# Optimization experiments

Measured on AMD Instinct MI355X. Metric: run time of the kernel, lower is better.

The kernel has to match this reference:

```python
"""Hybrid bidirectional encoder block with parallel head groups (Hymba-style), applied to two request groups with shared weights.

Each layer is one pre-normalised, adaLN-conditioned mixer sub-layer. A single combined input projection feeds two parallel head groups:
  A: short gated convolution mixer (LFM2 / Hymba style), y_A = B * dwconv3(C * x_in) * silu(z_A)
  B: Conformer convolution module, y_B = swish(headnorm(dwconv31(GLU(v, g)))) * silu(z_B)
The group outputs are concatenated, passed through one output projection, scaled by the adaLN gate and added to the residual stream. A final RMSNorm follows the trunk.

Inputs:
  x_prompt (BATCH, SEQ, D_MODEL), x_sample (DEC_BATCH, DEC_SEQ, D_MODEL)
  c_prompt (BATCH, D_MODEL), c_sample (DEC_BATCH, D_MODEL)  per-sequence conditioning vectors
  weights stacked over DEPTH layers.
Outputs: (y_prompt (BATCH, SEQ, D_MODEL), y_sample (DEC_BATCH, DEC_SEQ, D_MODEL)).
"""
import jax, jax.numpy as jnp
from jax import lax

D_MODEL = 1024
BATCH = 8
SEQ = 8192
DEPTH = 1
DEC_BATCH = 32
DEC_SEQ = 2048

MIX_WIDTH = D_MODEL
W_A = MIX_WIDTH // 2
W_B = MIX_WIDTH - W_A
HEAD_DIM = 64
N_HEADS_B = W_B // HEAD_DIM
CONV_A = 3
CONV_B = 31
RMS_EPS = 1e-6
LN_EPS = 1e-5
IN_COLS = 4 * W_A + 3 * W_B
SPLITS = (W_A, 2 * W_A, 3 * W_A, 4 * W_A, 4 * W_A + W_B, 4 * W_A + 2 * W_B)


def rmsnorm(x, g):
    xf = x.astype(jnp.float32)
    y = xf * lax.rsqrt(jnp.mean(xf * xf, axis=-1, keepdims=True) + RMS_EPS)
    return (y * g.astype(jnp.float32)).astype(x.dtype)


def dwconv(x, w):
    k = w.shape[0]
    pad = k // 2
    return lax.conv_general_dilated(
        x, w[:, None, :].astype(x.dtype), window_strides=(1,), padding=[(pad, pad)],
        dimension_numbers=("NWC", "WIO", "NWC"), feature_group_count=x.shape[-1])


def head_layernorm(x, g, b):
    bsz, L, _ = x.shape
    xf = x.astype(jnp.float32).reshape(bsz, L, N_HEADS_B, HEAD_DIM)
    mu = jnp.mean(xf, axis=-1, keepdims=True)
    var = jnp.mean(jnp.square(xf - mu), axis=-1, keepdims=True)
    y = ((xf - mu) * lax.rsqrt(var + LN_EPS)).reshape(bsz, L, W_B)
    return (y * g.astype(jnp.float32) + b.astype(jnp.float32)).astype(x.dtype)


def mixer_layer(x, c, norm_g, w_ada, b_ada, w_in, conv_a_w, conv_b_w, conv_b_b, ln_g, ln_b, w_out):
    mod = jax.nn.silu(c) @ w_ada + b_ada
    shift, scale, gate = jnp.split(mod, 3, axis=-1)
    h = rmsnorm(x, norm_g) * (1.0 + scale[:, None, :]) + shift[:, None, :]
    p = h @ w_in
    a_in, a_b, a_c, a_z, b_v, b_g, b_z = jnp.split(p, SPLITS, axis=-1)
    y_a = a_b * dwconv(a_c * a_in, conv_a_w) * jax.nn.silu(a_z)
    u = b_v * jax.nn.sigmoid(b_g)
    u = dwconv(u, conv_b_w) + conv_b_b
    y_b = jax.nn.silu(head_layernorm(u, ln_g, ln_b)) * jax.nn.silu(b_z)
    y = jnp.concatenate([y_a, y_b], axis=-1) @ w_out
    return x + gate[:, None, :] * y


def run_trunk(x, c, norm_g, w_ada, b_ada, w_in, conv_a_w, conv_b_w, conv_b_b, ln_g, ln_b, w_out, final_g):
    for l in range(DEPTH):
        x = mixer_layer(x, c, norm_g[l], w_ada[l], b_ada[l], w_in[l], conv_a_w[l],
                        conv_b_w[l], conv_b_b[l], ln_g[l], ln_b[l], w_out[l])
    return rmsnorm(x, final_g)


def setup_inputs(seed: int = 0) -> dict:
    key = jax.random.key(seed)
    ks = jax.random.split(key, 16)
    f32 = jnp.float32
    D = D_MODEL
    x_prompt = jax.random.normal(ks[0], (BATCH, SEQ, D), f32)
    x_sample = jax.random.normal(ks[1], (DEC_BATCH, DEC_SEQ, D), f32)
    c_prompt = jax.random.normal(ks[2], (BATCH, D), f32)
    c_sample = jax.random.normal(ks[3], (DEC_BATCH, D), f32)
    norm_g = 1.0 + 0.02 * jax.random.normal(ks[4], (DEPTH, D), f32)
    w_ada = jax.random.normal(ks[5], (DEPTH, D, 3 * D), f32) * (D ** -0.5)
    b_ada = 0.02 * jax.random.normal(ks[6], (DEPTH, 3 * D), f32)
    w_in = jax.random.normal(ks[7], (DEPTH, D, IN_COLS), f32) * (D ** -0.5)
    conv_a_w = jax.random.normal(ks[8], (DEPTH, CONV_A, W_A), f32) * (CONV_A ** -0.5)
    conv_b_w = jax.random.normal(ks[9], (DEPTH, CONV_B, W_B), f32) * (CONV_B ** -0.5)
    conv_b_b = 0.02 * jax.random.normal(ks[10], (DEPTH, W_B), f32)
    ln_g = 1.0 + 0.02 * jax.random.normal(ks[11], (DEPTH, W_B), f32)
    ln_b = 0.02 * jax.random.normal(ks[12], (DEPTH, W_B), f32)
    w_out = jax.random.normal(ks[13], (DEPTH, MIX_WIDTH, D), f32) * (MIX_WIDTH ** -0.5)
    final_g = 1.0 + 0.02 * jax.random.normal(ks[14], (D,), f32)
    return {"x_prompt": x_prompt, "x_sample": x_sample, "c_prompt": c_prompt, "c_sample": c_sample,
            "norm_g": norm_g, "w_ada": w_ada, "b_ada": b_ada, "w_in": w_in,
            "conv_a_w": conv_a_w, "conv_b_w": conv_b_w, "conv_b_b": conv_b_b,
            "ln_g": ln_g, "ln_b": ln_b, "w_out": w_out, "final_g": final_g}


def reference(x_prompt, x_sample, c_prompt, c_sample, norm_g, w_ada, b_ada, w_in,
              conv_a_w, conv_b_w, conv_b_b, ln_g, ln_b, w_out, final_g):
    y_prompt = run_trunk(x_prompt, c_prompt, norm_g, w_ada, b_ada, w_in, conv_a_w,
                         conv_b_w, conv_b_b, ln_g, ln_b, w_out, final_g)
    y_sample = run_trunk(x_sample, c_sample, norm_g, w_ada, b_ada, w_in, conv_a_w,
                         conv_b_w, conv_b_b, ln_g, ln_b, w_out, final_g)
    return (y_prompt, y_sample)
```

## Files before the change

### kernel.hip

```cpp
#include <hip/hip_runtime.h>
#include <hip/hip_cooperative_groups.h>
#include <cstdio>
namespace cg = cooperative_groups;

#define LAS __attribute__((address_space(3)))
typedef unsigned short bf16_t;
typedef short bf16x8 __attribute__((ext_vector_type(8)));
typedef float f32x4 __attribute__((ext_vector_type(4)));
typedef float f32x2 __attribute__((ext_vector_type(2)));
typedef unsigned u32x4 __attribute__((ext_vector_type(4)));
typedef unsigned u32x2 __attribute__((ext_vector_type(2)));

constexpr int D = 1024, T_TOK = 131072, T_PROMPT = 65536, NB = 40, INC = 3584;
constexpr int BM = 256, BK = 64, HALF = 128, HTB = HALF * BK * 2, STAGE_BYTES = 8 * HTB, NXCD = 8, WGM = 8;
constexpr int LDS_BYTES = 139264;

constexpr size_t WS_BT1 = 0;
constexpr size_t WS_BT2 = WS_BT1 + (size_t)INC * D * 2;
constexpr size_t WS_MODP = WS_BT2 + (size_t)D * D * 2;
constexpr size_t WS_GATE = WS_MODP + (size_t)4 * NB * 3072 * 4;
constexpr size_t WS_H = WS_GATE + (size_t)NB * D * 4;
constexpr size_t WS_G = WS_H + (size_t)T_TOK * D * 2;
constexpr size_t WS_Y = WS_G + (size_t)T_TOK * 2048 * 2;
constexpr size_t WS_END = WS_Y + (size_t)T_TOK * D * 2;

struct Params {
    const float *xp, *xs, *cp, *cs, *norm_g, *w_ada, *b_ada, *w_in, *conv_a, *conv_b, *conv_bb, *ln_g, *ln_b, *w_out, *final_g;
    float* out; unsigned char* ws;
};

__device__ __forceinline__ unsigned pk_bf16(float lo, float hi) { unsigned r; asm("v_cvt_pk_bf16_f32 %0, %1, %2" : "=v"(r) : "v"(lo), "v"(hi)); return r; }
__device__ __forceinline__ f32x2 unpk_bf16(unsigned w) { f32x2 r; r.x = __uint_as_float(w << 16); r.y = __uint_as_float(w & 0xffff0000u); return r; }
__device__ __forceinline__ float sigmoid_f(float v) { return __builtin_amdgcn_rcpf(1.0f + __expf(-v)); }
__device__ __forceinline__ float silu_f(float v) { return v * sigmoid_f(v); }
__device__ __forceinline__ float wave_sum(float v) {
#pragma unroll
    for (int o = 1; o < 64; o <<= 1) v += __shfl_xor(v, o);
    return v;
}

__host__ __device__ __forceinline__ int lds_byte(int r, int c) { const int st = (r >> 4) * 2 + (c >> 5), rr = r & 15, cc = c & 31, ob = rr * 64 + cc * 2; return st * 1024 + (ob ^ (((ob >> 9) & 1) << 5)); }
__host__ __device__ __forceinline__ void stage_rc(int b, int& R, int& C) { const int st = b / 1024, sb = b % 1024, swz = sb ^ (((sb >> 9) & 1) << 5); R = (st >> 1) * 16 + swz / 64; C = (st & 1) * 32 + (swz % 64) / 2; }

struct Unit { int pm, pn; };
struct Gemm { const bf16_t* A; const bf16_t* Bt; int M, N, K; };

struct StaticOrder {
    int nM, nN, nwg, G, c;
    __device__ void init(int M, int N, int G_, int c_) { nM = M / BM; nN = N / BM; nwg = nM * nN; G = G_; c = c_; }
    __device__ bool next(int i, Unit& u) const {
        const long L = (long)i * G + c; if (L >= nwg) return false;
        int wgid = (int)L; { const int q = nwg / NXCD, r = nwg % NXCD, xcd = wgid % NXCD, off = wgid / NXCD; wgid = (xcd < r ? xcd * (q + 1) : r * (q + 1) + (xcd - r) * q) + off; }
        const int nig = WGM * nN, gid = wgid / nig, fm = gid * WGM, gsz = (nM - fm) < WGM ? (nM - fm) : WGM;
        u.pm = fm + ((wgid % nig) % gsz); u.pn = (wgid % nig) / gsz; return true;
    }
};
struct PanelOrder {
    int nP, G, c;
    __device__ bool next(int i, Unit& u) const { const int panel = (i >> 2) * G + c; if (panel >= nP) return false; u.pm = panel; u.pn = i & 3; return true; }
};

template <class Epi, class Sched>
__device__ __forceinline__ void gemm_phase(LAS unsigned char* lds, const Gemm g, const Sched& S, Epi& E) {
    const int tid = threadIdx.x, wid = __builtin_amdgcn_readfirstlane(tid >> 6), lane = tid & 63, wr = wid >> 2, wc = wid & 3, fr = lane & 15, fq = lane >> 4;
    const int K = g.K, nt = K / BK;
    unsigned voffA[2];
#pragma unroll
    for (int i = 0; i < 2; ++i) { int R, C; stage_rc(tid * 16 + i * 8192, R, C); voffA[i] = (unsigned)(R * K + C) * 2u; }
    const size_t kstep = (size_t)(BK * 2);
    const size_t hstep = (size_t)HALF * K * 2;
    const size_t tstep = 2 * hstep;
    const unsigned ldsw = (unsigned)wid * 1024u;
    const int aoff = lds_byte(wr * 64 + fr, fq * 8), boff = lds_byte(wc * 32 + fr, fq * 8);
#define PG8_SA(b, h) (((b) * 2 + (h)) * HTB)
#define PG8_SB(b, h) ((4 + (b) * 2 + (h)) * HTB)
#define PG8_STAGE(bufoff, gbase, voff) do { _Pragma("unroll") for (int _i = 0; _i < 2; ++_i) \
        __builtin_amdgcn_global_load_lds((const unsigned*)((const char*)(gbase) + (voff)[_i]), (LAS unsigned*)(lds + (bufoff) + ldsw + _i * 8192), 16, 0, 0); } while (0)
#define PG8_LDA(dst, b, h) do { _Pragma("unroll") for (int m = 0; m < 4; ++m) _Pragma("unroll") for (int k = 0; k < 2; ++k) dst[m][k] = *(const LAS bf16x8*)(lds + PG8_SA(b, h) + aoff + m * 2048 + k * 1024); } while (0)
#define PG8_LDB(dst, b, h) do { _Pragma("unroll") for (int n = 0; n < 2; ++n) _Pragma("unroll") for (int k = 0; k < 2; ++k) dst[n][k] = *(const LAS bf16x8*)(lds + PG8_SB(b, h) + boff + n * 2048 + k * 1024); } while (0)
#define PG8_MMA(ai, bj, At, Bt) do { __builtin_amdgcn_s_setprio(1); _Pragma("unroll") for (int m = 0; m < 4; ++m) _Pragma("unroll") for (int n = 0; n < 2; ++n) _Pragma("unroll") for (int k = 0; k < 2; ++k) \
        acc[ai][bj][m][n] = __builtin_amdgcn_mfma_f32_16x16x32_bf16(Bt[n][k], At[m][k], acc[ai][bj][m][n], 0, 0, 0); __builtin_amdgcn_s_setprio(0); } while (0)
#define PG8_WAIT_V(n) asm volatile("s_waitcnt vmcnt(" #n ")" ::: "memory")
#define PG8_WAIT_L(n) asm volatile("s_waitcnt lgkmcnt(" #n ")" ::: "memory")
#define PG8_BAR __builtin_amdgcn_s_barrier()
#define PG8_SCHED __builtin_amdgcn_sched_barrier(0)
    Unit cur, nxt; int ui = 0;
    if (!S.next(0, cur)) return;
    f32x4 acc[2][2][4][2];
#pragma unroll
    for (int a = 0; a < 2; ++a)
#pragma unroll
        for (int b = 0; b < 2; ++b)
#pragma unroll
            for (int m = 0; m < 4; ++m)
#pragma unroll
                for (int n = 0; n < 2; ++n) acc[a][b][m][n] = (f32x4){0.f, 0.f, 0.f, 0.f};
    bf16x8 At[4][2], B0[2][2], B1[2][2];
    const char* cA = (const char*)g.A + (size_t)cur.pm * tstep; const char* cB = (const char*)g.Bt + (size_t)cur.pn * tstep;
    PG8_STAGE(PG8_SB(0, 0), cB, voffA); PG8_STAGE(PG8_SA(0, 0), cA, voffA); PG8_STAGE(PG8_SB(0, 1), cB + hstep, voffA); PG8_STAGE(PG8_SA(0, 1), cA + hstep, voffA);
    if (wr == 1) PG8_BAR;
    PG8_WAIT_V(4); PG8_BAR;
    PG8_STAGE(PG8_SB(1, 0), cB + kstep, voffA); PG8_STAGE(PG8_SA(1, 0), cA + kstep, voffA); PG8_STAGE(PG8_SB(1, 1), cB + hstep + kstep, voffA);
    PG8_WAIT_V(6); PG8_BAR;
    for (;;) {
        const bool has_next = S.next(ui + 1, nxt);
        const char* nA = has_next ? (const char*)g.A + (size_t)nxt.pm * tstep : cA; const char* nB = has_next ? (const char*)g.Bt + (size_t)nxt.pn * tstep : cB;
        for (int t = 0; t < nt; t += 2) {
            const bool last = (t == nt - 2);
            const char* a1 = cA + (size_t)(t + 1) * kstep;
            const char* a2 = last ? nA : cA + (size_t)(t + 2) * kstep; const char* b2 = last ? nB : cB + (size_t)(t + 2) * kstep;
            const char* a3 = a2 + kstep; const char* b3 = b2 + kstep;
            PG8_LDB(B0, 0, 0); PG8_SCHED; PG8_LDA(At, 0, 0); PG8_STAGE(PG8_SA(1, 1), a1 + hstep, voffA);
            PG8_WAIT_L(8); PG8_BAR; PG8_WAIT_L(0); PG8_MMA(0, 0, At, B0); PG8_BAR; PG8_SCHED;
            PG8_LDB(B1, 0, 1); PG8_STAGE(PG8_SB(0, 0), b2, voffA);
            PG8_BAR; PG8_WAIT_L(0); PG8_MMA(0, 1, At, B1); PG8_BAR;
            PG8_LDA(At, 0, 1); PG8_STAGE(PG8_SA(0, 0), a2, voffA);
            PG8_BAR; PG8_WAIT_L(0); PG8_MMA(1, 0, At, B0); PG8_BAR; PG8_SCHED;
            PG8_STAGE(PG8_SB(0, 1), b2 + hstep, voffA);
            PG8_WAIT_V(6); PG8_BAR; PG8_MMA(1, 1, At, B1); PG8_BAR;
            PG8_LDB(B0, 1, 0); PG8_SCHED; PG8_LDA(At, 1, 0); PG8_STAGE(PG8_SA(0, 1), a2 + hstep, voffA);
            PG8_WAIT_L(8); PG8_BAR; PG8_WAIT_L(0); PG8_MMA(0, 0, At, B0); PG8_BAR; PG8_SCHED;
            PG8_LDB(B1, 1, 1); PG8_STAGE(PG8_SB(1, 0), b3, voffA);
            PG8_BAR; PG8_WAIT_L(0); PG8_MMA(0, 1, At, B1); PG8_BAR;
            PG8_LDA(At, 1, 1); PG8_STAGE(PG8_SA(1, 0), a3, voffA);
            PG8_BAR; PG8_WAIT_L(0); PG8_MMA(1, 0, At, B0); PG8_BAR; PG8_SCHED;
            PG8_STAGE(PG8_SB(1, 1), b3 + hstep, voffA);
            PG8_WAIT_V(6); PG8_BAR; PG8_MMA(1, 1, At, B1); PG8_BAR;
        }
        E(acc, cur, wr, wc, fr, fq, wid, lane);
        if (!has_next) break;
#pragma unroll
        for (int a = 0; a < 2; ++a)
#pragma unroll
            for (int b = 0; b < 2; ++b)
#pragma unroll
                for (int m = 0; m < 4; ++m)
#pragma unroll
                    for (int n = 0; n < 2; ++n) acc[a][b][m][n] = (f32x4){0.f, 0.f, 0.f, 0.f};
        cur = nxt; cA = nA; cB = nB; ++ui;
    }
    PG8_WAIT_V(0);
    if (wr == 0) PG8_BAR;
    PG8_BAR;
}

struct EpiGate {
    bf16_t* G;
    __device__ __forceinline__ void operator()(const f32x4 (&acc)[2][2][4][2], const Unit& u, int wr, int wc, int fr, int fq, int, int) {
        const int row0 = u.pm * BM + wr * 64 + fr;
        if (u.pn < 8) {
            const int ch = u.pn * 64 + wc * 16 + fq * 4;
#pragma unroll
            for (int ai = 0; ai < 2; ++ai)
#pragma unroll
                for (int m = 0; m < 4; ++m) {
                    bf16_t* rp = G + (size_t)(row0 + ai * HALF + m * 16) * 2048 + ch;
                    const f32x4 vin = acc[ai][0][m][0], vb = acc[ai][0][m][1], vc = acc[ai][1][m][0], vz = acc[ai][1][m][1];
                    f32x4 q = vc * vin, gg;
#pragma unroll
                    for (int j = 0; j < 4; ++j) gg[j] = vb[j] * silu_f(vz[j]);
                    u32x2 wq, wg; wq.x = pk_bf16(q[0], q[1]); wq.y = pk_bf16(q[2], q[3]); wg.x = pk_bf16(gg[0], gg[1]); wg.y = pk_bf16(gg[2], gg[3]);
                    *(u32x2*)rp = wq; *(u32x2*)(rp + 512) = wg;
                }
        } else if (u.pn < 12) {
#pragma unroll
            for (int ai = 0; ai < 2; ++ai)
#pragma unroll
                for (int m = 0; m < 4; ++m)
#pragma unroll
                    for (int bj = 0; bj < 2; ++bj) {
                        const int ch = (u.pn - 8) * 128 + bj * 64 + wc * 16 + fq * 4;
                        const f32x4 v = acc[ai][bj][m][0], gt = acc[ai][bj][m][1]; f32x4 uu;
#pragma unroll
                        for (int j = 0; j < 4; ++j) uu[j] = v[j] * sigmoid_f(gt[j]);
                        u32x2 w; w.x = pk_bf16(uu[0], uu[1]); w.y = pk_bf16(uu[2], uu[3]);
                        *(u32x2*)(G + (size_t)(row0 + ai * HALF + m * 16) * 2048 + 1024 + ch) = w;
                    }
        } else {
#pragma unroll
            for (int ai = 0; ai < 2; ++ai)
#pragma unroll
                for (int m = 0; m < 4; ++m)
#pragma unroll
                    for (int bj = 0; bj < 2; ++bj) {
                        const int ch = (u.pn - 12) * 256 + bj * 128 + wc * 32 + fq * 8;
                        const f32x4 z0 = acc[ai][bj][m][0], z1 = acc[ai][bj][m][1]; f32x4 s0, s1;
#pragma unroll
                        for (int j = 0; j < 4; ++j) { s0[j] = silu_f(z0[j]); s1[j] = silu_f(z1[j]); }
                        u32x4 w; w.x = pk_bf16(s0[0], s0[1]); w.y = pk_bf16(s0[2], s0[3]); w.z = pk_bf16(s1[0], s1[1]); w.w = pk_bf16(s1[2], s1[3]);
                        *(u32x4*)(G + (size_t)(row0 + ai * HALF + m * 16) * 2048 + 1536 + ch) = w;
                    }
        }
    }
};
__device__ __forceinline__ int bt1_row(int col) {
    int pn, bj, wc, n, fq, j;
    if (col < 2048) { const int role = col >> 9, ch = col & 511; pn = ch >> 6; const int cl = ch & 63; wc = cl >> 4; fq = (cl >> 2) & 3; j = cl & 3; bj = role >> 1; n = role & 1; }
    else if (col < 3072) { const int role = (col - 2048) >> 9, ch = col & 511; pn = 8 + (ch >> 7); const int cl = ch & 127; bj = cl >> 6; wc = (cl >> 4) & 3; fq = (cl >> 2) & 3; j = cl & 3; n = role; }
    else { const int ch = col - 3072; pn = 12 + (ch >> 8); const int cl = ch & 255; bj = cl >> 7; wc = (cl >> 5) & 3; fq = (cl >> 3) & 3; n = (cl >> 2) & 1; j = cl & 3; }
    return pn * 256 + bj * 128 + wc * 32 + n * 16 + fq * 4 + j;
}

struct EpiOut {
    const float *xp, *xs, *gate, *fg; float* out; LAS float* red; float ssq[2][4];
    __device__ __forceinline__ void operator()(const f32x4 (&acc)[2][2][4][2], const Unit& u, int wr, int wc, int fr, int fq, int wid, int lane) {
        const int prow = u.pm * BM; const int bb = prow < T_PROMPT ? (prow >> 13) : 8 + ((prow - T_PROMPT) >> 11);
        const float* xb = prow < T_PROMPT ? xp + (size_t)prow * D : xs + (size_t)(prow - T_PROMPT) * D;
        float* ob = out + (size_t)prow * D;
        const int col0 = u.pn * BM + wc * 32 + fq * 4;
        if (u.pn == 0) {
#pragma unroll
            for (int a = 0; a < 2; ++a)
#pragma unroll
                for (int m = 0; m < 4; ++m) ssq[a][m] = 0.f;
        }
        f32x4 gv[2][2];
#pragma unroll
        for (int bj = 0; bj < 2; ++bj)
#pragma unroll
            for (int n = 0; n < 2; ++n) gv[bj][n] = *(const f32x4*)(gate + bb * D + col0 + bj * HALF + n * 16);
#pragma unroll
        for (int ai = 0; ai < 2; ++ai)
#pragma unroll
            for (int m = 0; m < 4; ++m) {
                const int lr = ai * HALF + wr * 64 + m * 16 + fr;
                const float* xr = xb + (size_t)lr * D + col0; float* orow = ob + (size_t)lr * D + col0;
                f32x4 xv[2][2];
#pragma unroll
                for (int bj = 0; bj < 2; ++bj)
#pragma unroll
                    for (int n = 0; n < 2; ++n) xv[bj][n] = *(const f32x4*)(xr + bj * HALF + n * 16);
                float s = ssq[ai][m];
#pragma unroll
                for (int bj = 0; bj < 2; ++bj)
#pragma unroll
                    for (int n = 0; n < 2; ++n) { const f32x4 z = xv[bj][n] + gv[bj][n] * acc[ai][bj][m][n]; *(f32x4*)(orow + bj * HALF + n * 16) = z; s += (z[0] * z[0] + z[1] * z[1]) + (z[2] * z[2] + z[3] * z[3]); }
                ssq[ai][m] = s;
            }
        if (u.pn == 3) {
#pragma unroll
            for (int ai = 0; ai < 2; ++ai)
#pragma unroll
                for (int m = 0; m < 4; ++m) { float s = ssq[ai][m]; s += __shfl_xor(s, 16); s += __shfl_xor(s, 32); if (fq == 0) red[(ai * HALF + wr * 64 + m * 16 + fr) * 4 + wc] = s; }
            __builtin_amdgcn_fence(__ATOMIC_RELEASE, "workgroup");
            asm volatile("s_waitcnt vmcnt(0) lgkmcnt(0)" ::: "memory");
            __builtin_amdgcn_s_barrier(); asm volatile("" ::: "memory");
            __builtin_amdgcn_s_barrier(); asm volatile("" ::: "memory");
            __builtin_amdgcn_fence(__ATOMIC_ACQUIRE, "workgroup");
            const f32x4* fg4 = (const f32x4*)fg;
            f32x4 fgv[4];
#pragma unroll
            for (int j = 0; j < 4; ++j) fgv[j] = fg4[lane + 64 * j];
            for (int i = 0; i < 32; i += 2) {
                const int lr = wid * 32 + i;
                f32x4* o0 = (f32x4*)(ob + (size_t)lr * D); f32x4* o1 = o0 + 256;
                f32x4 v0[4], v1[4];
#pragma unroll
                for (int j = 0; j < 4; ++j) { v0[j] = o0[lane + 64 * j]; v1[j] = o1[lane + 64 * j]; }
                const f32x4 r0 = *(const LAS f32x4*)(red + lr * 4), r1 = *(const LAS f32x4*)(red + lr * 4 + 4);
                const float rs0 = rsqrtf(((r0[0] + r0[1]) + (r0[2] + r0[3])) * (1.0f / D) + 1e-6f), rs1 = rsqrtf(((r1[0] + r1[1]) + (r1[2] + r1[3])) * (1.0f / D) + 1e-6f);
#pragma unroll
                for (int j = 0; j < 4; ++j) { o0[lane + 64 * j] = v0[j] * rs0 * fgv[j]; o1[lane + 64 * j] = v1[j] * rs1 * fgv[j]; }
            }
        }
    }
};

__device__ __forceinline__ void p0_mod_item(const Params& p, LAS unsigned char* lds, int item) {
    const int tid = threadIdx.x, wid = tid >> 6, lane = tid & 63;
    const int cgp = item >> 2, kc = item & 3;
    LAS float* s = (LAS float*)lds;
    LAS float* wp = (LAS float*)(lds + 40960);
    for (int idx = tid; idx < NB * 256; idx += 512) {
        const int b = idx >> 8, kk = idx & 255;
        const float c = b < 8 ? p.cp[b * D + kc * 256 + kk] : p.cs[(b - 8) * D + kc * 256 + kk];
        s[kk * NB + b] = silu_f(c);
    }
    __syncthreads();
    const int col = cgp * 64 + lane;
    const float* wbase = p.w_ada + (size_t)(kc * 256 + wid * 32) * 3072 + col;
    float wv[32];
#pragma unroll
    for (int kk = 0; kk < 32; ++kk) wv[kk] = wbase[(size_t)kk * 3072];
    float acc[NB];
#pragma unroll
    for (int b = 0; b < NB; ++b) acc[b] = 0.f;
#pragma unroll
    for (int kk = 0; kk < 32; ++kk) {
        const LAS f32x4* sr = (const LAS f32x4*)(s + (wid * 32 + kk) * NB);
#pragma unroll
        for (int b4 = 0; b4 < NB / 4; ++b4) { const f32x4 sv = sr[b4];
            acc[b4 * 4 + 0] += sv[0] * wv[kk]; acc[b4 * 4 + 1] += sv[1] * wv[kk]; acc[b4 * 4 + 2] += sv[2] * wv[kk]; acc[b4 * 4 + 3] += sv[3] * wv[kk]; }
    }
#pragma unroll
    for (int b = 0; b < NB; ++b) wp[(wid * NB + b) * 64 + lane] = acc[b];
    __syncthreads();
    float* modp = (float*)(p.ws + WS_MODP);
    for (int idx = tid; idx < NB * 64; idx += 512) {
        const int b = idx >> 6, l = idx & 63; float t = 0.f;
#pragma unroll
        for (int w = 0; w < 8; ++w) t += wp[(w * NB + b) * 64 + l];
        modp[((size_t)kc * NB + b) * 3072 + cgp * 64 + l] = t;
    }
}
template <bool PERM>
__device__ __forceinline__ void p0_transpose_item(const float* W, int N, bf16_t* Bt, LAS unsigned char* lds, int item) {
    const int tid = threadIdx.x; const int nct = N >> 6, kb = item / nct, cb = item % nct, k0 = kb * 64, c0 = cb * 64;
    LAS float* tile = (LAS float*)lds;
#pragma unroll
    for (int i = 0; i < 8; ++i) { const int idx = i * 512 + tid, kk = idx >> 6, cc = idx & 63; tile[kk * 65 + cc] = W[(size_t)(k0 + kk) * N + c0 + cc]; }
    __syncthreads();
#pragma unroll
    for (int i = 0; i < 4; ++i) { const int idx = i * 512 + tid, cc = idx >> 5, kp = idx & 31;
        const int col = c0 + cc, row = PERM ? bt1_row(col) : col;
        *(unsigned*)(Bt + (size_t)row * D + k0 + 2 * kp) = pk_bf16(tile[(2 * kp) * 65 + cc], tile[(2 * kp + 1) * 65 + cc]); }
}
__device__ __forceinline__ void phase0(const Params& p, LAS unsigned char* lds) {
    constexpr int N_MOD = 192, N_T1 = 16 * (INC / 64), N_T2 = 16 * (D / 64);
    for (int it = blockIdx.x; it < N_MOD + N_T1 + N_T2; it += gridDim.x) {
        if (it < N_MOD) p0_mod_item(p, lds, it);
        else if (it < N_MOD + N_T1) p0_transpose_item<true>(p.w_in, INC, (bf16_t*)(p.ws + WS_BT1), lds, it - N_MOD);
        else p0_transpose_item<false>(p.w_out, D, (bf16_t*)(p.ws + WS_BT2), lds, it - N_MOD - N_T1);
        __syncthreads();
    }
}

__device__ __forceinline__ void phase1(const Params& p, LAS unsigned char* lds) {
    const int tid = threadIdx.x, wid = tid >> 6, lane = tid & 63;
    LAS float* cA = (LAS float*)lds; LAS float* cB = cA + D;
    const float* modp = (const float*)(p.ws + WS_MODP);
    float* gate = (float*)(p.ws + WS_GATE);
    bf16_t* H = (bf16_t*)(p.ws + WS_H);
    for (int chunk = blockIdx.x; chunk < T_TOK / 512; chunk += gridDim.x) {
        const int row0 = chunk * 512;
        const int bb = row0 < T_PROMPT ? (row0 >> 13) : 8 + ((row0 - T_PROMPT) >> 11);
        const bool first = row0 < T_PROMPT ? ((row0 & 8191) == 0) : (((row0 - T_PROMPT) & 2047) == 0);
        __syncthreads();
        for (int j = tid; j < D; j += 512) {
            float sh = p.b_ada[j], sc = p.b_ada[D + j];
#pragma unroll
            for (int q = 0; q < 4; ++q) { sh += modp[((size_t)q * NB + bb) * 3072 + j]; sc += modp[((size_t)q * NB + bb) * 3072 + D + j]; }
            cA[j] = p.norm_g[j] * (1.0f + sc); cB[j] = sh;
            if (first) { float gt = p.b_ada[2 * D + j];
#pragma unroll
                for (int q = 0; q < 4; ++q) gt += modp[((size_t)q * NB + bb) * 3072 + 2 * D + j];
                gate[bb * D + j] = gt; }
        }
        __syncthreads();
        const float* xb = row0 < T_PROMPT ? p.xp + (size_t)row0 * D : p.xs + (size_t)(row0 - T_PROMPT) * D;
        f32x4 a4[4], b4[4];
#pragma unroll
        for (int j = 0; j < 4; ++j) { a4[j] = *(const LAS f32x4*)(cA + (lane + 64 * j) * 4); b4[j] = *(const LAS f32x4*)(cB + (lane + 64 * j) * 4); }
        for (int r = 0; r < 64; r += 2) {
            const int lr = wid * 64 + r;
            const f32x4* x0 = (const f32x4*)(xb + (size_t)lr * D); const f32x4* x1 = x0 + 256;
            f32x4 v0[4], v1[4]; float s0 = 0.f, s1 = 0.f;
#pragma unroll
            for (int j = 0; j < 4; ++j) { v0[j] = x0[lane + 64 * j]; v1[j] = x1[lane + 64 * j]; }
#pragma unroll
            for (int j = 0; j < 4; ++j) { s0 += (v0[j][0] * v0[j][0] + v0[j][1] * v0[j][1]) + (v0[j][2] * v0[j][2] + v0[j][3] * v0[j][3]); s1 += (v1[j][0] * v1[j][0] + v1[j][1] * v1[j][1]) + (v1[j][2] * v1[j][2] + v1[j][3] * v1[j][3]); }
            const float rs0 = rsqrtf(wave_sum(s0) * (1.0f / D) + 1e-6f), rs1 = rsqrtf(wave_sum(s1) * (1.0f / D) + 1e-6f);
            u32x2* h0 = (u32x2*)(H + (size_t)(row0 + lr) * D); u32x2* h1 = h0 + 256;
#pragma unroll
            for (int j = 0; j < 4; ++j) {
                const f32x4 y0 = v0[j] * rs0 * a4[j] + b4[j], y1 = v1[j] * rs1 * a4[j] + b4[j];
                u32x2 w0, w1; w0.x = pk_bf16(y0[0], y0[1]); w0.y = pk_bf16(y0[2], y0[3]); w1.x = pk_bf16(y1[0], y1[1]); w1.y = pk_bf16(y1[2], y1[3]);
                h0[lane + 64 * j] = w0; h1[lane + 64 * j] = w1;
            }
        }
    }
}

constexpr int TR = 16;
constexpr int TT = 2 * TR;
__device__ __forceinline__ void phase3(const Params& p, LAS unsigned char* lds) {
    const int tid = threadIdx.x, wid = tid >> 6, lane = tid & 63;
    const unsigned* Gu = (const unsigned*)(p.ws + WS_G);
    unsigned* Yu = (unsigned*)(p.ws + WS_Y);
    const int cgp = wid & 3, th = wid >> 2, dcol = cgp * 64 + lane, chB = 2 * dcol;
    f32x2 wB[31];
#pragma unroll
    for (int k = 0; k < 31; ++k) wB[k] = *(const f32x2*)(p.conv_b + k * 512 + chB);
    const f32x2 bias = *(const f32x2*)(p.conv_bb + chB), lg = *(const f32x2*)(p.ln_g + chB), lb = *(const f32x2*)(p.ln_b + chB);
    LAS f32x2* st = (LAS f32x2*)(lds + wid * (TR * 66 * 8));
    LAS f32x2* ms = (LAS f32x2*)(lds + 8 * (TR * 66 * 8) + wid * 512);
    const int dcA = tid & 255, thA = tid >> 8, chA = 2 * dcA;
    const f32x2 wa0 = *(const f32x2*)(p.conv_a + chA), wa1 = *(const f32x2*)(p.conv_a + 512 + chA), wa2 = *(const f32x2*)(p.conv_a + 1024 + chA);
    for (int tile = blockIdx.x; tile < T_TOK / TT; tile += gridDim.x) {
        const int t0 = tile * TT;
        const int L = t0 < T_PROMPT ? 8192 : 2048, seq_lo = t0 & ~(L - 1), seq_hi = seq_lo + L;
        {
            const int tb = t0 + th * TR;
            unsigned uw[TR + 30];
#pragma unroll
            for (int i = 0; i < TR + 30; ++i) { const int tok = tb - 15 + i; uw[i] = (tok >= seq_lo && tok < seq_hi) ? Gu[(size_t)tok * 1024 + 512 + dcol] : 0u; }
            f32x2 cb[TR];
#pragma unroll
            for (int i = 0; i < TR; ++i) {
                f32x2 a = bias;
#pragma unroll
                for (int k = 0; k < 31; ++k) a = __builtin_elementwise_fma(wB[k], unpk_bf16(uw[i + k]), a);
                cb[i] = a;
            }
#pragma unroll
            for (int i = 0; i < TR; ++i) { f32x2 sq; sq.x = cb[i].x + cb[i].y; sq.y = cb[i].x * cb[i].x + cb[i].y * cb[i].y; st[i * 66 + lane] = sq; }
            asm volatile("s_waitcnt lgkmcnt(0)" ::: "memory");
            {
                const int tk = lane & (TR - 1), hd = (lane >> 5);
                const LAS f32x4* rp = (const LAS f32x4*)(st + tk * 66 + hd * 32);
                float S = 0.f, Q = 0.f;
#pragma unroll
                for (int e = 0; e < 16; ++e) { const f32x4 v = rp[e]; S += v[0] + v[2]; Q += v[1] + v[3]; }
                const float mean = S * (1.0f / 64.0f), var = Q * (1.0f / 64.0f) - mean * mean;
                f32x2 mr; mr.x = mean; mr.y = rsqrtf(fmaxf(var, 0.f) + 1e-5f);
                if ((lane & 31) < TR) ms[hd * 32 + tk] = mr;
            }
            asm volatile("s_waitcnt lgkmcnt(0)" ::: "memory");
#pragma unroll
            for (int i = 0; i < TR; ++i) {
                const int tok = tb + i;
                const f32x2 mr = ms[(lane >> 5) * 32 + i];
                const f32x2 szv = unpk_bf16(Gu[(size_t)tok * 1024 + 768 + dcol]);
                f32x2 y = (cb[i] - mr.x) * mr.y * lg + lb;
                y.x = silu_f(y.x) * szv.x; y.y = silu_f(y.y) * szv.y;
                Yu[(size_t)tok * 512 + 256 + dcol] = pk_bf16(y.x, y.y);
            }
            asm volatile("s_waitcnt lgkmcnt(0)" ::: "memory");
        }
        {
            const int tb = t0 + thA * TR;
            unsigned qw[TR + 2];
#pragma unroll
            for (int i = 0; i < TR + 2; ++i) { const int tok = tb - 1 + i; qw[i] = (tok >= seq_lo && tok < seq_hi) ? Gu[(size_t)tok * 1024 + dcA] : 0u; }
#pragma unroll
            for (int i = 0; i < TR; ++i) {
                const int tok = tb + i;
                const f32x2 gg = unpk_bf16(Gu[(size_t)tok * 1024 + 256 + dcA]);
                const f32x2 cv = wa0 * unpk_bf16(qw[i]) + wa1 * unpk_bf16(qw[i + 1]) + wa2 * unpk_bf16(qw[i + 2]);
                const f32x2 y = gg * cv;
                Yu[(size_t)tok * 512 + dcA] = pk_bf16(y.x, y.y);
            }
        }
    }
}

__global__ void __launch_bounds__(512, 2) fwd_kernel(Params p) {
    extern __shared__ __attribute__((aligned(16))) unsigned char shm[];
    LAS unsigned char* lds = (LAS unsigned char*)shm;
    cg::grid_group grid = cg::this_grid();
    phase0(p, lds);
    grid.sync();
    phase1(p, lds);
    grid.sync();
    {
        Gemm g; g.A = (const bf16_t*)(p.ws + WS_H); g.Bt = (const bf16_t*)(p.ws + WS_BT1); g.M = T_TOK; g.N = INC; g.K = D;
        StaticOrder S; S.init(T_TOK, INC, (int)gridDim.x, (int)blockIdx.x);
        EpiGate E; E.G = (bf16_t*)(p.ws + WS_G);
        gemm_phase(lds, g, S, E);
    }
    grid.sync();
    phase3(p, lds);
    grid.sync();
    {
        Gemm g; g.A = (const bf16_t*)(p.ws + WS_Y); g.Bt = (const bf16_t*)(p.ws + WS_BT2); g.M = T_TOK; g.N = D; g.K = D;
        PanelOrder S; S.nP = T_TOK / BM; S.G = (int)gridDim.x; S.c = (int)blockIdx.x;
        EpiOut E; E.xp = p.xp; E.xs = p.xs; E.gate = (const float*)(p.ws + WS_GATE); E.fg = p.final_g; E.out = p.out; E.red = (LAS float*)(lds + STAGE_BYTES);
        gemm_phase(lds, g, S, E);
    }
}

extern "C" void kernel_launch(void* const* d_in, const int* in_sizes, int n_in, void* d_out, int out_size, void* d_ws, size_t ws_size, hipStream_t stream) {
    static int grid_blocks = 0;
    if (grid_blocks == 0) {
        if (n_in != 15 || ws_size < WS_END) { fprintf(stderr, "kernel_launch: unexpected n_in %d / ws_size %zu (need %zu)\n", n_in, ws_size, (size_t)WS_END); grid_blocks = -1; return; }
        int dev = 0, cus = 0, per_cu = 0;
        (void)hipGetDevice(&dev);
        (void)hipDeviceGetAttribute(&cus, hipDeviceAttributeMultiprocessorCount, dev);
        if (hipFuncSetAttribute((const void*)fwd_kernel, hipFuncAttributeMaxDynamicSharedMemorySize, LDS_BYTES) != hipSuccess) { fprintf(stderr, "kernel_launch: hipFuncSetAttribute failed\n"); grid_blocks = -1; return; }
        if (hipOccupancyMaxActiveBlocksPerMultiprocessor(&per_cu, (const void*)fwd_kernel, 512, LDS_BYTES) != hipSuccess || per_cu < 1) { fprintf(stderr, "kernel_launch: occupancy query failed (%d)\n", per_cu); (void)hipGetLastError(); per_cu = 1; }
        grid_blocks = cus * 1;
        fprintf(stderr, "kernel_launch: cus %d per_cu %d grid %d\n", cus, per_cu, grid_blocks);
    }
    if (grid_blocks < 0) return;
    Params p{};
    p.xp = (const float*)d_in[0]; p.xs = (const float*)d_in[1]; p.cp = (const float*)d_in[2]; p.cs = (const float*)d_in[3];
    p.norm_g = (const float*)d_in[4]; p.w_ada = (const float*)d_in[5]; p.b_ada = (const float*)d_in[6]; p.w_in = (const float*)d_in[7];
    p.conv_a = (const float*)d_in[8]; p.conv_b = (const float*)d_in[9]; p.conv_bb = (const float*)d_in[10]; p.ln_g = (const float*)d_in[11];
    p.ln_b = (const float*)d_in[12]; p.w_out = (const float*)d_in[13]; p.final_g = (const float*)d_in[14];
    p.out = (float*)d_out; p.ws = (unsigned char*)d_ws;
    void* args[] = {&p};
    hipError_t e = hipLaunchCooperativeKernel((const void*)fwd_kernel, dim3(grid_blocks), dim3(512), args, LDS_BYTES, stream);
    if (e != hipSuccess) fprintf(stderr, "cooperative launch failed: %s (grid %d)\n", hipGetErrorString(e), grid_blocks);
}
```

Before: 1.945 ms.

## Replace output GEMM with register-streamed B-fragment kernel over 64-row tiles

Stores the w_out transpose in an MFMA-fragment-ordered layout so each wave loads its B operand straight from global memory into registers. A new phase4 processes 64-token tiles: only the A tile (Y) is staged into LDS via global_load_lds, prefetched for the next tile while the epilogue runs. The epilogue applies the residual, gate and final RMSNorm. This removes LDS staging of B and changes the tile shape for the output projection, at the cost of re-reading the 2 MB weight from L2 for every tile. It also adds REP_* macros, default 1, for repeating phases as timing experiments.

New measurement: 1.839 ms. -5.4%, faster.

```diff
diff --git a/kernel.hip b/kernel.hip
--- a/kernel.hip
+++ b/kernel.hip
@@ -11,6 +11,18 @@
 typedef unsigned u32x4 __attribute__((ext_vector_type(4)));
 typedef unsigned u32x2 __attribute__((ext_vector_type(2)));
 
+#ifndef REP_P1
+#define REP_P1 1
+#endif
+#ifndef REP_P2
+#define REP_P2 1
+#endif
+#ifndef REP_P3
+#define REP_P3 1
+#endif
+#ifndef REP_P4
+#define REP_P4 1
+#endif
 constexpr int D = 1024, T_TOK = 131072, T_PROMPT = 65536, NB = 40, INC = 3584;
 constexpr int BM = 256, BK = 64, HALF = 128, HTB = HALF * BK * 2, STAGE_BYTES = 8 * HTB, NXCD = 8, WGM = 8;
 constexpr int LDS_BYTES = 139264;
@@ -49,15 +61,15 @@
     int nM, nN, nwg, G, c;
     __device__ void init(int M, int N, int G_, int c_) { nM = M / BM; nN = N / BM; nwg = nM * nN; G = G_; c = c_; }
     __device__ bool next(int i, Unit& u) const {
-        const long L = (long)i * G + c; if (L >= nwg) return false;
-        int wgid = (int)L; { const int q = nwg / NXCD, r = nwg % NXCD, xcd = wgid % NXCD, off = wgid / NXCD; wgid = (xcd < r ? xcd * (q + 1) : r * (q + 1) + (xcd - r) * q) + off; }
+        const long L = (long)i * G + c; if (L >= (long)REP_P2 * nwg) return false;
+        int wgid = (int)(L % nwg); { const int q = nwg / NXCD, r = nwg % NXCD, xcd = wgid % NXCD, off = wgid / NXCD; wgid = (xcd < r ? xcd * (q + 1) : r * (q + 1) + (xcd - r) * q) + off; }
         const int nig = WGM * nN, gid = wgid / nig, fm = gid * WGM, gsz = (nM - fm) < WGM ? (nM - fm) : WGM;
         u.pm = fm + ((wgid % nig) % gsz); u.pn = (wgid % nig) / gsz; return true;
     }
 };
 struct PanelOrder {
     int nP, G, c;
-    __device__ bool next(int i, Unit& u) const { const int panel = (i >> 2) * G + c; if (panel >= nP) return false; u.pm = panel; u.pn = i & 3; return true; }
+    __device__ bool next(int i, Unit& u) const { const int panel_ = (i >> 2) * G + c; if (panel_ >= REP_P4 * nP) return false; const int panel = panel_ % nP; u.pm = panel; u.pn = i & 3; return true; }
 };
 
 template <class Epi, class Sched>
@@ -303,6 +315,11 @@
         modp[((size_t)kc * NB + b) * 3072 + cgp * 64 + l] = t;
     }
 }
+__device__ __forceinline__ size_t bt2f_elem(int col, int k) {
+    const int wv = col >> 7, c7 = col & 127, np = c7 >> 5, c5 = c7 & 31, fq = c5 >> 3, nlo = (c5 >> 2) & 1, j = c5 & 3;
+    const int n = np * 2 + nlo, frb = fq * 4 + j, nb = wv * 8 + n, kb = k >> 5, fqk = (k >> 3) & 3, e = k & 7;
+    return ((size_t)((nb * 32 + kb) * 64 + fqk * 16 + frb)) * 8 + e;
+}
 template <bool PERM>
 __device__ __forceinline__ void p0_transpose_item(const float* W, int N, bf16_t* Bt, LAS unsigned char* lds, int item) {
     const int tid = threadIdx.x; const int nct = N >> 6, kb = item / nct, cb = item % nct, k0 = kb * 64, c0 = cb * 64;
@@ -312,8 +329,9 @@
     __syncthreads();
 #pragma unroll
     for (int i = 0; i < 4; ++i) { const int idx = i * 512 + tid, cc = idx >> 5, kp = idx & 31;
-        const int col = c0 + cc, row = PERM ? bt1_row(col) : col;
-        *(unsigned*)(Bt + (size_t)row * D + k0 + 2 * kp) = pk_bf16(tile[(2 * kp) * 65 + cc], tile[(2 * kp + 1) * 65 + cc]); }
+        const int col = c0 + cc;
+        const size_t off = PERM ? (size_t)bt1_row(col) * D + k0 + 2 * kp : bt2f_elem(col, k0 + 2 * kp);
+        *(unsigned*)(Bt + off) = pk_bf16(tile[(2 * kp) * 65 + cc], tile[(2 * kp + 1) * 65 + cc]); }
 }
 __device__ __forceinline__ void phase0(const Params& p, LAS unsigned char* lds) {
     constexpr int N_MOD = 192, N_T1 = 16 * (INC / 64), N_T2 = 16 * (D / 64);
@@ -331,8 +349,8 @@
     const float* modp = (const float*)(p.ws + WS_MODP);
     float* gate = (float*)(p.ws + WS_GATE);
     bf16_t* H = (bf16_t*)(p.ws + WS_H);
-    for (int chunk = blockIdx.x; chunk < T_TOK / 512; chunk += gridDim.x) {
-        const int row0 = chunk * 512;
+    for (int chunk_ = blockIdx.x; chunk_ < REP_P1 * (T_TOK / 512); chunk_ += gridDim.x) {
+        const int chunk = chunk_ % (T_TOK / 512); const int row0 = chunk * 512;
         const int bb = row0 < T_PROMPT ? (row0 >> 13) : 8 + ((row0 - T_PROMPT) >> 11);
         const bool first = row0 < T_PROMPT ? ((row0 & 8191) == 0) : (((row0 - T_PROMPT) & 2047) == 0);
         __syncthreads();
@@ -386,8 +404,8 @@
     LAS f32x2* ms = (LAS f32x2*)(lds + 8 * (TR * 66 * 8) + wid * 512);
     const int dcA = tid & 255, thA = tid >> 8, chA = 2 * dcA;
     const f32x2 wa0 = *(const f32x2*)(p.conv_a + chA), wa1 = *(const f32x2*)(p.conv_a + 512 + chA), wa2 = *(const f32x2*)(p.conv_a + 1024 + chA);
-    for (int tile = blockIdx.x; tile < T_TOK / TT; tile += gridDim.x) {
-        const int t0 = tile * TT;
+    for (int tile_ = blockIdx.x; tile_ < REP_P3 * (T_TOK / TT); tile_ += gridDim.x) {
+        const int tile = tile_ % (T_TOK / TT); const int t0 = tile * TT;
         const int L = t0 < T_PROMPT ? 8192 : 2048, seq_lo = t0 & ~(L - 1), seq_hi = seq_lo + L;
         {
             const int tb = t0 + th * TR;
@@ -444,6 +462,90 @@
     }
 }
 
+
+constexpr int P4_RED = 131072;
+constexpr int P4_NT = T_TOK / 64;
+__device__ __forceinline__ void phase4(const Params& p, LAS unsigned char* lds) {
+    const int tid = threadIdx.x, wid = __builtin_amdgcn_readfirstlane(tid >> 6), lane = tid & 63, fr = lane & 15, fq = lane >> 4;
+    const bf16_t* Y = (const bf16_t*)(p.ws + WS_Y);
+    const bf16x8* Bf = (const bf16x8*)(p.ws + WS_BT2) + (size_t)wid * 8 * 32 * 64 + lane;
+    const float* gate = (const float*)(p.ws + WS_GATE);
+    LAS float* red = (LAS float*)(lds + P4_RED);
+    const int sb = lane * 16, swz = sb ^ (((sb >> 9) & 1) << 5), r_l = swz >> 6, c_l = (swz & 63) >> 1;
+    const int aoff = fr * 64 + ((fq * 16) ^ ((fr >> 3) << 5));
+    const int colw = wid * 128 + fq * 8;
+#define P4_DMA(t0_) do { _Pragma("unroll") for (int _i = 0; _i < 16; ++_i) { const int chunk = wid * 16 + _i, kt = chunk >> 3, st = chunk & 7, R = (st >> 1) * 16 + r_l, C = (st & 1) * 32 + c_l; \
+        __builtin_amdgcn_global_load_lds((const unsigned*)(Y + (size_t)((t0_) + R) * D + kt * 64 + C), (LAS unsigned*)(lds + chunk * 1024), 16, 0, 0); } } while (0)
+    int tile = blockIdx.x;
+    if (tile >= REP_P4 * P4_NT) return;
+    P4_DMA((tile % P4_NT) * 64);
+    for (; tile < REP_P4 * P4_NT; tile += gridDim.x) {
+        const int t0 = (tile % P4_NT) * 64;
+        asm volatile("s_waitcnt vmcnt(0)" ::: "memory"); __builtin_amdgcn_s_barrier(); asm volatile("" ::: "memory");
+        f32x4 acc[4][8];
+#pragma unroll
+        for (int m = 0; m < 4; ++m)
+#pragma unroll
+            for (int n = 0; n < 8; ++n) acc[m][n] = (f32x4){0.f, 0.f, 0.f, 0.f};
+        bf16x8 b0[8], b1[8], a[4];
+#pragma unroll
+        for (int n = 0; n < 8; ++n) b0[n] = Bf[(size_t)(n * 32) * 64];
+#pragma unroll 1
+        for (int kb = 0; kb < 32; kb += 2) {
+#pragma unroll
+            for (int n = 0; n < 8; ++n) b1[n] = Bf[(size_t)(n * 32 + kb + 1) * 64];
+#pragma unroll
+            for (int m = 0; m < 4; ++m) a[m] = *(const LAS bf16x8*)(lds + (kb >> 1) * 8192 + (m * 2) * 1024 + aoff);
+#pragma unroll
+            for (int m = 0; m < 4; ++m)
+#pragma unroll
+                for (int n = 0; n < 8; ++n) acc[m][n] = __builtin_amdgcn_mfma_f32_16x16x32_bf16(b0[n], a[m], acc[m][n], 0, 0, 0);
+            const int kn = (kb + 2) & 31;
+#pragma unroll
+            for (int n = 0; n < 8; ++n) b0[n] = Bf[(size_t)(n * 32 + kn) * 64];
+#pragma unroll
+            for (int m = 0; m < 4; ++m) a[m] = *(const LAS bf16x8*)(lds + (kb >> 1) * 8192 + (m * 2 + 1) * 1024 + aoff);
+#pragma unroll
+            for (int m = 0; m < 4; ++m)
+#pragma unroll
+                for (int n = 0; n < 8; ++n) acc[m][n] = __builtin_amdgcn_mfma_f32_16x16x32_bf16(b1[n], a[m], acc[m][n], 0, 0, 0);
+        }
+        asm volatile("s_waitcnt lgkmcnt(0)" ::: "memory"); __builtin_amdgcn_s_barrier(); asm volatile("" ::: "memory");
+        { const int nx = tile + (int)gridDim.x; if (nx < REP_P4 * P4_NT) P4_DMA((nx % P4_NT) * 64); }
+        const int bb = t0 < T_PROMPT ? (t0 >> 13) : 8 + ((t0 - T_PROMPT) >> 11);
+        const float* xb = (t0 < T_PROMPT ? p.xp + (size_t)t0 * D : p.xs + (size_t)(t0 - T_PROMPT) * D) + colw;
+        const float* gb = gate + bb * D + colw;
+#pragma unroll
+        for (int m = 0; m < 4; ++m) {
+            const float* xr = xb + (size_t)(m * 16 + fr) * D; float s = 0.f;
+#pragma unroll
+            for (int np = 0; np < 4; ++np) {
+                const f32x4 x0 = *(const f32x4*)(xr + np * 32), x1 = *(const f32x4*)(xr + np * 32 + 4);
+                const f32x4 g0 = *(const f32x4*)(gb + np * 32), g1 = *(const f32x4*)(gb + np * 32 + 4);
+                const f32x4 z0 = x0 + g0 * acc[m][2 * np], z1 = x1 + g1 * acc[m][2 * np + 1];
+                acc[m][2 * np] = z0; acc[m][2 * np + 1] = z1;
+                s += (z0[0] * z0[0] + z0[1] * z0[1]) + (z0[2] * z0[2] + z0[3] * z0[3]) + (z1[0] * z1[0] + z1[1] * z1[1]) + (z1[2] * z1[2] + z1[3] * z1[3]);
+            }
+            s += __shfl_xor(s, 16); s += __shfl_xor(s, 32);
+            if (fq == 0) red[(m * 16 + fr) * 8 + wid] = s;
+        }
+        asm volatile("s_waitcnt lgkmcnt(0)" ::: "memory"); __builtin_amdgcn_s_barrier(); asm volatile("" ::: "memory");
+        float* ob = p.out + (size_t)t0 * D + colw;
+        const float* fgb = p.final_g + colw;
+#pragma unroll
+        for (int m = 0; m < 4; ++m) {
+            const f32x4 ra = *(const LAS f32x4*)(red + (m * 16 + fr) * 8), rb = *(const LAS f32x4*)(red + (m * 16 + fr) * 8 + 4);
+            const float rs = rsqrtf((((ra[0] + ra[1]) + (ra[2] + ra[3])) + ((rb[0] + rb[1]) + (rb[2] + rb[3]))) * (1.0f / D) + 1e-6f);
+            float* orow = ob + (size_t)(m * 16 + fr) * D;
+#pragma unroll
+            for (int np = 0; np < 4; ++np) {
+                const f32x4 f0 = *(const f32x4*)(fgb + np * 32), f1 = *(const f32x4*)(fgb + np * 32 + 4);
+                *(f32x4*)(orow + np * 32) = acc[m][2 * np] * rs * f0; *(f32x4*)(orow + np * 32 + 4) = acc[m][2 * np + 1] * rs * f1;
+            }
+        }
+    }
+#undef P4_DMA
+}
 __global__ void __launch_bounds__(512, 2) fwd_kernel(Params p) {
     extern __shared__ __attribute__((aligned(16))) unsigned char shm[];
     LAS unsigned char* lds = (LAS unsigned char*)shm;
@@ -461,12 +563,7 @@
     grid.sync();
     phase3(p, lds);
     grid.sync();
-    {
-        Gemm g; g.A = (const bf16_t*)(p.ws + WS_Y); g.Bt = (const bf16_t*)(p.ws + WS_BT2); g.M = T_TOK; g.N = D; g.K = D;
-        PanelOrder S; S.nP = T_TOK / BM; S.G = (int)gridDim.x; S.c = (int)blockIdx.x;
-        EpiOut E; E.xp = p.xp; E.xs = p.xs; E.gate = (const float*)(p.ws + WS_GATE); E.fg = p.final_g; E.out = p.out; E.red = (LAS float*)(lds + STAGE_BYTES);
-        gemm_phase(lds, g, S, E);
-    }
+    phase4(p, lds);
 }
 
 extern "C" void kernel_launch(void* const* d_in, const int* in_sizes, int n_in, void* d_out, int out_size, void* d_ws, size_t ws_size, hipStream_t stream) {
```
